# Optimization experiments

Hardware: AMD Instinct MI355X
Metric: run time of the kernel (lower is better)

Reference implementation:

```python
import jax, jax.numpy as jnp
from jax import lax

D_MODEL = 1024
BATCH = 8
SEQ = 4096
DEPTH = 2

GRID_W = 64
CTX_LEN = 256
N_MIXERS = 2
N_RWKV = (DEPTH + 1) // 2
N_ATTN = DEPTH // 2
RWKV_HEAD = 64
RWKV_HEADS = D_MODEL // RWKV_HEAD
DECAY_LORA = 64
AAA_LORA = 64
GATE_LORA = 128
GN_EPS = 64e-5
ATTN_HEAD = 64
ATTN_HEADS = D_MODEL // ATTN_HEAD
KV_HEADS = 4
KV_GROUP = ATTN_HEADS // KV_HEADS
Q_BLOCK = 128
ROPE_THETA = 10000.0
D_FF = 4 * D_MODEL
NORM_EPS = 1e-6


def rms_norm(x, gain, eps=NORM_EPS):
    xf = x.astype(jnp.float32)
    y = xf * lax.rsqrt(jnp.mean(xf * xf, -1, keepdims=True) + eps)
    return (y * gain.astype(jnp.float32)).astype(x.dtype)


def modulate(h, shift, scale):
    return h * (1 + scale) + shift


def sqrelu_mlp(h, w1, w2):
    return jnp.square(jax.nn.relu(h @ w1)) @ w2


def grid_shift(x, rows):
    b, s, d = x.shape
    q = d // 4
    g = x.reshape(b, rows, GRID_W, d)
    left = jnp.pad(g[:, :, :-1, :q], ((0, 0), (0, 0), (1, 0), (0, 0)))
    right = jnp.pad(g[:, :, 1:, q:2 * q], ((0, 0), (0, 0), (0, 1), (0, 0)))
    up = jnp.pad(g[:, :-1, :, 2 * q:3 * q], ((0, 0), (1, 0), (0, 0), (0, 0)))
    down = jnp.pad(g[:, 1:, :, 3 * q:], ((0, 0), (0, 1), (0, 0), (0, 0)))
    return jnp.concatenate([left, right, up, down], -1).reshape(b, s, d)


def seq_shift(x):
    h = x.shape[-1] // 2
    prev = jnp.pad(x[:, :-1, :h], ((0, 0), (1, 0), (0, 0)))
    nxt = jnp.pad(x[:, 1:, h:], ((0, 0), (0, 1), (0, 0)))
    return jnp.concatenate([prev, nxt], -1)


def _wkv_step(state, inp):
    r, w, k, v, kk, bvec = inp
    sa = jnp.einsum('bhvk,bhk->bhv', state, -kk)
    state = state * w[:, :, None, :] + sa[..., None] * bvec[:, :, None, :] + v[..., None] * k[:, :, None, :]
    y = jnp.einsum('bhvk,bhk->bhv', state, r)
    return state, y


def wkv_scan(r, w, k, v, kk, bvec, state0, reverse):
    seqs = tuple(jnp.swapaxes(t, 0, 1) for t in (r, w, k, v, kk, bvec))
    state, y = lax.scan(_wkv_step, state0, seqs, reverse=reverse)
    return state, jnp.swapaxes(y, 0, 1)


def _rwkv_project(h, hs, mu, wr, wk, wv, w0, w1, w2, a0, a1, a2, g1, g2, k_k, k_a):
    b, t, d = h.shape
    hf = h.astype(jnp.float32)
    xx = hs.astype(jnp.float32) - hf
    xr, xw, xk, xv, xa, xg = [hf + xx * mu[j] for j in range(6)]
    split = lambda z: z.reshape(b, t, RWKV_HEADS, RWKV_HEAD)
    r = xr @ wr
    k = xk @ wk
    v = xv @ wv
    g = jax.nn.sigmoid(xg @ g1) @ g2
    kk = split(k * k_k)
    kk = kk * lax.rsqrt(jnp.sum(kk * kk, -1, keepdims=True) + 1e-12)
    dirs = []
    for dr in range(2):
        w_log = -jax.nn.softplus(-(w0[dr] + jnp.tanh(xw @ w1[dr]) @ w2[dr])) - 0.5
        decay = jnp.exp(-jnp.exp(w_log))
        a = jax.nn.sigmoid(a0[dr] + (xa @ a1[dr]) @ a2[dr])
        k_dir = k * (1 + (a - 1) * k_a)
        dirs.append((split(decay), split(k_dir), split(a)))
    return split(r), split(v), g, kk, dirs


def _rwkv_scans(p, init_f, init_b):
    r, v, g, kk, dirs = p
    (dec_f, k_f, a_f), (dec_b, k_b, a_b) = dirs
    s_f, y_f = wkv_scan(r, dec_f, k_f, v, kk, kk * a_f, init_f, False)
    s_b, y_b = wkv_scan(r, dec_b, k_b, v, kk, kk * a_b, init_b, True)
    return s_f, s_b, y_f + y_b


def _rwkv_readout(y, p, r_k, ln_w, ln_b, wo, out_dtype):
    r, v, g, kk, dirs = p
    b, t = y.shape[:2]
    mean = jnp.mean(y, -1, keepdims=True)
    var = jnp.mean(jnp.square(y - mean), -1, keepdims=True)
    yn = ((y - mean) * lax.rsqrt(var + GN_EPS)).reshape(b, t, D_MODEL) * ln_w + ln_b
    bonus = (jnp.sum(r * dirs[0][1] * r_k, -1, keepdims=True)
             + jnp.sum(r * dirs[1][1] * r_k, -1, keepdims=True)) * v
    out = (yn + bonus.reshape(b, t, D_MODEL)) * g
    return (out @ wo).astype(out_dtype)


def rwkv_mix(h_lat, h_ctx, rows, need_ctx, mu, wr, wk, wv, wo, w0, w1, w2, a0, a1, a2, g1, g2, k_k, k_a, r_k, ln_w, ln_b):
    pw = (mu, wr, wk, wv, w0, w1, w2, a0, a1, a2, g1, g2, k_k, k_a)
    zero = jnp.zeros((h_lat.shape[0], RWKV_HEADS, RWKV_HEAD, RWKV_HEAD), jnp.float32)
    p_ctx = _rwkv_project(h_ctx, seq_shift(h_ctx), *pw)
    s_f, s_b, y_ctx = _rwkv_scans(p_ctx, zero, zero)
    p_lat = _rwkv_project(h_lat, grid_shift(h_lat, rows), *pw)
    _, _, y_lat = _rwkv_scans(p_lat, s_f, s_b)
    o_lat = _rwkv_readout(y_lat, p_lat, r_k, ln_w, ln_b, wo, h_lat.dtype)
    o_ctx = _rwkv_readout(y_ctx, p_ctx, r_k, ln_w, ln_b, wo, h_ctx.dtype) if need_ctx else None
    return o_lat, o_ctx


def rope_2d_tables(n_tokens):
    t = jnp.arange(n_tokens)
    row = (t // GRID_W).astype(jnp.float32)
    col = (t % GRID_W).astype(jnp.float32)
    half = ATTN_HEAD // 2
    freqs = ROPE_THETA ** (-jnp.arange(0, half, 2, dtype=jnp.float32) / half)
    ang = jnp.stack([row[:, None] * freqs, col[:, None] * freqs], 0)
    return jnp.cos(ang), jnp.sin(ang)


def apply_rope_2d(x, cos, sin):
    half = ATTN_HEAD // 2
    quarter = half // 2
    outs = []
    for ax in range(2):
        xa = x[..., ax * half:(ax + 1) * half]
        x1, x2 = xa[..., :quarter], xa[..., quarter:]
        c = cos[ax][None, :, None, :]
        s = sin[ax][None, :, None, :]
        outs += [x1 * c - x2 * s, x2 * c + x1 * s]
    return jnp.concatenate(outs, -1)


def attn_mix(h_lat, h_ctx, cos, sin, need_ctx, wqkv, q_norm, k_norm, wo):
    nq = ATTN_HEADS * ATTN_HEAD
    nk = KV_HEADS * ATTN_HEAD
    scale = ATTN_HEAD ** -0.5

    def project(h):
        b, t, _ = h.shape
        qkv = h @ wqkv
        q = qkv[..., :nq].reshape(b, t, ATTN_HEADS, ATTN_HEAD)
        k = qkv[..., nq:nq + nk].reshape(b, t, KV_HEADS, ATTN_HEAD)
        v = qkv[..., nq + nk:].reshape(b, t, KV_HEADS, ATTN_HEAD)
        q = rms_norm(q, q_norm).astype(jnp.float32)
        k = rms_norm(k, k_norm).astype(jnp.float32)
        return q, k, v.astype(jnp.float32)

    ql, kl, vl = project(h_lat)
    ql = apply_rope_2d(ql, cos, sin)
    kl = apply_rope_2d(kl, cos, sin)
    qc, kc, vc = project(h_ctx)
    k_all = jnp.concatenate([kl, kc], 1)
    v_all = jnp.concatenate([vl, vc], 1)
    b, s = ql.shape[:2]
    nb = s // Q_BLOCK
    qb = ql.reshape(b, nb, Q_BLOCK, KV_HEADS, KV_GROUP, ATTN_HEAD).transpose(1, 0, 2, 3, 4, 5)

    def block(q):
        sc = jnp.einsum('bqkgd,bskd->bkgqs', q, k_all) * scale
        p = jax.nn.softmax(sc, -1)
        return jnp.einsum('bkgqs,bskd->bqkgd', p, v_all)

    o = lax.map(block, qb)
    o_lat = (o.transpose(1, 0, 2, 3, 4, 5).reshape(b, s, nq) @ wo).astype(h_lat.dtype)
    o_ctx = None
    if need_ctx:
        c_len = qc.shape[1]
        qg = qc.reshape(b, c_len, KV_HEADS, KV_GROUP, ATTN_HEAD)
        p = jax.nn.softmax(jnp.einsum('bqkgd,bskd->bkgqs', qg, kc) * scale, -1)
        oc = jnp.einsum('bkgqs,bskd->bqkgd', p, vc).reshape(b, c_len, nq)
        o_ctx = (oc @ wo).astype(h_ctx.dtype)
    return o_lat, o_ctx


def setup_inputs(seed: int = 0) -> dict:
    key = jax.random.key(seed)
    ks = iter(jax.random.split(key, 48))
    D = D_MODEL
    nrm = lambda shape, std: jax.random.normal(next(ks), shape, jnp.float32) * std
    uni = lambda shape, lo, hi: jax.random.uniform(next(ks), shape, jnp.float32, lo, hi)
    qkv_w = (ATTN_HEADS + 2 * KV_HEADS) * ATTN_HEAD
    return {
        "x": nrm((BATCH, SEQ, D), 1.0),
        "c": nrm((BATCH, D), 1.0),
        "ctx": nrm((BATCH, CTX_LEN, D), 1.0),
        "c_ctx": nrm((D,), 1.0),
        "w_mod": nrm((DEPTH, D, 6 * D), 0.5 * D ** -0.5),
        "b_mod": nrm((DEPTH, 6 * D), 0.01),
        "norm_mix": 1.0 + nrm((DEPTH, D), 0.05),
        "norm_mlp": 1.0 + nrm((DEPTH, D), 0.05),
        "mlp_w1": nrm((DEPTH, D, D_FF), D ** -0.5),
        "mlp_w2": nrm((DEPTH, D_FF, D), D_FF ** -0.5),
        "rwkv_mu": uni((N_RWKV, 6, D), 0.0, 1.0),
        "rwkv_wr": nrm((N_RWKV, D, D), D ** -0.5),
        "rwkv_wk": nrm((N_RWKV, D, D), D ** -0.5),
        "rwkv_wv": nrm((N_RWKV, D, D), D ** -0.5),
        "rwkv_wo": nrm((N_RWKV, D, D), D ** -0.5),
        "rwkv_w0": uni((N_RWKV, 2, D), -4.0, 1.0),
        "rwkv_w1": nrm((N_RWKV, 2, D, DECAY_LORA), D ** -0.5),
        "rwkv_w2": nrm((N_RWKV, 2, DECAY_LORA, D), 0.5 * DECAY_LORA ** -0.5),
        "rwkv_a0": nrm((N_RWKV, 2, D), 0.1),
        "rwkv_a1": nrm((N_RWKV, 2, D, AAA_LORA), D ** -0.5),
        "rwkv_a2": nrm((N_RWKV, 2, AAA_LORA, D), 0.5 * AAA_LORA ** -0.5),
        "rwkv_g1": nrm((N_RWKV, D, GATE_LORA), D ** -0.5),
        "rwkv_g2": nrm((N_RWKV, GATE_LORA, D), GATE_LORA ** -0.5),
        "rwkv_k_k": 0.85 + nrm((N_RWKV, D), 0.05),
        "rwkv_k_a": 1.0 + nrm((N_RWKV, D), 0.05),
        "rwkv_r_k": nrm((N_RWKV, RWKV_HEADS, RWKV_HEAD), 0.1),
        "rwkv_ln_w": 1.0 + nrm((N_RWKV, D), 0.05),
        "rwkv_ln_b": nrm((N_RWKV, D), 0.01),
        "attn_wqkv": nrm((N_ATTN, D, qkv_w), D ** -0.5),
        "attn_q_norm": 1.0 + nrm((N_ATTN, ATTN_HEAD), 0.05),
        "attn_k_norm": 1.0 + nrm((N_ATTN, ATTN_HEAD), 0.05),
        "attn_wo": nrm((N_ATTN, ATTN_HEADS * ATTN_HEAD, D), (ATTN_HEADS * ATTN_HEAD) ** -0.5),
        "final_norm": 1.0 + nrm((D,), 0.05),
    }


def reference(x, c, ctx, c_ctx, w_mod, b_mod, norm_mix, norm_mlp, mlp_w1, mlp_w2,
              rwkv_mu, rwkv_wr, rwkv_wk, rwkv_wv, rwkv_wo, rwkv_w0, rwkv_w1, rwkv_w2,
              rwkv_a0, rwkv_a1, rwkv_a2, rwkv_g1, rwkv_g2, rwkv_k_k, rwkv_k_a, rwkv_r_k,
              rwkv_ln_w, rwkv_ln_b, attn_wqkv, attn_q_norm, attn_k_norm, attn_wo, final_norm):
    s = x.shape[1]
    rows = s // GRID_W
    cos, sin = rope_2d_tables(s)
    sc = jax.nn.silu(c)
    scc = jax.nn.silu(c_ctx)
    xl, xc = x, ctx
    for i in range(DEPTH):
        j = i // N_MIXERS
        need_ctx = i < DEPTH - 1
        m_l = jnp.split(sc @ w_mod[i] + b_mod[i], 6, -1)
        m_c = jnp.split(scc @ w_mod[i] + b_mod[i], 6, -1)
        h_l = modulate(rms_norm(xl, norm_mix[i]), m_l[0][:, None], m_l[1][:, None])
        h_c = modulate(rms_norm(xc, norm_mix[i]), m_c[0], m_c[1])
        if i % N_MIXERS == 0:
            o_l, o_c = rwkv_mix(h_l, h_c, rows, need_ctx, rwkv_mu[j], rwkv_wr[j], rwkv_wk[j], rwkv_wv[j], rwkv_wo[j],
                                rwkv_w0[j], rwkv_w1[j], rwkv_w2[j], rwkv_a0[j], rwkv_a1[j], rwkv_a2[j],
                                rwkv_g1[j], rwkv_g2[j], rwkv_k_k[j], rwkv_k_a[j], rwkv_r_k[j],
                                rwkv_ln_w[j], rwkv_ln_b[j])
# ... rest of the reference not shown
```

## Files before the change

kernel.hip:

```cpp
#include <hip/hip_runtime.h>
#include <hip/hip_cooperative_groups.h>
#include <cstdint>
#include <cstring>
#include <cstdio>
namespace cg = cooperative_groups;

#ifndef SINGLE_LAUNCH
#define SINGLE_LAUNCH 1
#endif

typedef unsigned short bf16_t;
typedef short bf16x8 __attribute__((ext_vector_type(8)));
typedef float f32x2 __attribute__((ext_vector_type(2)));
typedef float f32x4 __attribute__((ext_vector_type(4)));
typedef float f32x16 __attribute__((ext_vector_type(16)));
typedef __bf16 bf16x2_t __attribute__((ext_vector_type(2)));
#define DI __device__ __forceinline__

constexpr int D = 1024, NB = 8, SEQ = 4096, CTXL = 256;
constexpr int NL = NB * SEQ, NC = NB * CTXL, NT = NL + NC, DFF = 4096;
constexpr int NKEY = SEQ + CTXL;
constexpr int NTHREADS = 512;
constexpr int ROWB = 144;
constexpr int GEMM_STAGE = (256 + 128) * ROWB;
// ... 207 lines not shown
    G_LDA(At, 0, 1); G_STAGEV(G_SA(0, 0), a2, voffA);
    G_BAR; G_WAIT_L(0); G_MMA(1, 0, At, B0); G_BAR; G_SCHED;
    G_STAGEV(G_SB(0, 1), b2 + hstep, voff);
    G_WAIT_V(6); G_BAR; G_MMA(1, 1, At, B1); G_BAR;
    G_LDB(B0, 1, 0); G_SCHED; G_LDA(At, 1, 0); G_STAGEV(G_SA(0, 1), a2 + hstep, voffA);
    G_WAIT_L(8); G_BAR; G_WAIT_L(0); G_MMA(0, 0, At, B0); G_BAR; G_SCHED;
    G_LDB(B1, 1, 1); G_STAGEV(G_SB(1, 0), b3, voff);
    G_BAR; G_WAIT_L(0); G_MMA(0, 1, At, B1); G_BAR;
    G_LDA(At, 1, 1); G_STAGEV(G_SA(1, 0), a3, voffA);
    G_BAR; G_WAIT_L(0); G_MMA(1, 0, At, B0); G_BAR; G_SCHED;
    G_STAGEV(G_SB(1, 1), b3 + hstep, voff);
    G_WAIT_V(6); G_BAR; G_MMA(1, 1, At, B1); G_BAR;
  }
  { G_LDB(B0, 0, 0); G_LDA(At, 0, 0); G_STAGEV(G_SA(1, 1), cA + (size_t)(nt - 1) * kstep + hstep, voffA);
    G_BAR; G_WAIT_L(0); G_MMA(0, 0, At, B0); G_BAR;
    G_LDB(B1, 0, 1); G_BAR; G_WAIT_L(0); G_MMA(0, 1, At, B1); G_BAR;
    G_LDA(At, 0, 1); G_WAIT_V(4); G_BAR; G_WAIT_L(0); G_MMA(1, 0, At, B0); G_MMA(1, 1, At, B1); G_BAR; }
  { G_LDB(B0, 1, 0); G_LDA(At, 1, 0); G_WAIT_V(2); G_BAR; G_WAIT_L(0); G_MMA(0, 0, At, B0); G_BAR;
    G_LDB(B1, 1, 1); G_WAIT_V(0); G_BAR; G_WAIT_L(0); G_MMA(0, 1, At, B1); G_BAR;
    G_LDA(At, 1, 1); G_BAR; G_WAIT_L(0); G_MMA(1, 0, At, B0); G_MMA(1, 1, At, B1); G_BAR; }
  if (wr == 0) G_BAR;
}

DI void convert_tile(const TJob& jb, int t, char* lds) {
  float* tile = (float*)lds;
  const int tid = threadIdx.x;
  const int tk = t / jb.tiles_n, tn = t % jb.tiles_n;
  const int k0 = tk * 64, n0 = tn * 64;
  __syncthreads();
#pragma unroll
  for (int i = 0; i < 2; ++i) {
    const int idx = tid + 512 * i, row = idx >> 4, c4 = idx & 15;
    const float4 v = *(const float4*)(jb.src + (size_t)(k0 + row) * jb.N + n0 + c4 * 4);
    tile[row * 65 + c4 * 4 + 0] = v.x; tile[row * 65 + c4 * 4 + 1] = v.y; tile[row * 65 + c4 * 4 + 2] = v.z; tile[row * 65 + c4 * 4 + 3] = v.w;
  }
  __syncthreads();
  const int n = tid >> 3, kc = tid & 7;
  float v[8];
#pragma unroll
  for (int j = 0; j < 8; ++j) v[j] = tile[(kc * 8 + j) * 65 + n];
  uint4 o;
  o.x = pack2(v[0], v[1]); o.y = pack2(v[2], v[3]); o.z = pack2(v[4], v[5]); o.w = pack2(v[6], v[7]);
  *(uint4*)(jb.dst + (size_t)(n0 + n) * jb.K + k0 + kc * 8) = o;
}

DI void mod_unit(const Params& p, int mu_, char* lds) {
  const int tid = threadIdx.x;
  const int layer = mu_ / 96, cc = mu_ % 96;
  float* sc = (float*)lds;
  float* red = sc + 9 * 1024;
  __syncthreads();
  for (int i = tid; i < 9 * 1024; i += 512) {
    const int row = i >> 10, k = i & 1023;
    const float v = row < 8 ? p.c[row * 1024 + k] : p.c_ctx[k];
    sc[i] = v / (1.f + __expf(-v));
  }
  __syncthreads();
  const int kg = tid >> 6, col = tid & 63;
  const float* w = p.w_mod + (size_t)layer * 1024 * 6144 + cc * 64 + col;
  float a[9];
#pragma unroll
  for (int r = 0; r < 9; ++r) a[r] = 0.f;
#pragma unroll 4
  for (int k = kg * 128; k < kg * 128 + 128; ++k) {
    const float wv = w[(size_t)k * 6144];
#pragma unroll
    for (int r = 0; r < 9; ++r) a[r] += sc[r * 1024 + k] * wv;
  }
#pragma unroll
  for (int r = 0; r < 9; ++r) red[(kg * 9 + r) * 64 + col] = a[r];
  __syncthreads();
  for (int i = tid; i < 576; i += 512) {
    const int r = i >> 6, cl = i & 63;
    float s = 0.f;
#pragma unroll
    for (int g = 0; g < 8; ++g) s += red[(g * 9 + r) * 64 + cl];
    const int n = cc * 64 + cl;
    p.MOD[(layer * 9 + r) * 6144 + n] = s + p.b_mod[layer * 6144 + n];
  }
  __syncthreads();
}

DI void sincos_d(double a, double& s, double& c) {
  const double n = rint(a * 0.6366197723675814);
  const double r = (a - n * 1.5707963267948966) - n * 6.123233995736766e-17;
  const double r2 = r * r;
// ... 136 lines not shown
#pragma unroll
        for (int ti = 0; ti < 4; ++ti) {
          const int t = mt * 256 + wt * 64 + ti * 16 + lr;
          const int fl = wf * 64 + pp * 32 + lq * 8;
          f32x4 a = acc[2 * pp][ti], b = acc[2 * pp + 1][ti];
          if (nt == 24) {
#pragma unroll
            for (int j = 0; j < 4; ++j) { a[j] = sigmoidf_(a[j]); b[j] = sigmoidf_(b[j]); }
            store_bf8(p.L1 + (size_t)t * 384 + fl, a, b);
          } else if (nt == 25) {
#pragma unroll
            for (int j = 0; j < 4; ++j) { a[j] = tanhf_(a[j]); b[j] = tanhf_(b[j]); }
            store_bf8(p.L1 + (size_t)t * 384 + 128 + fl, a, b);
          } else {
            store_bf8(p.L1 + (size_t)t * 384 + 256 + fl, a, b);
          }
        }
    }
  }
  for (int v0 = blockIdx.x; v0 < NRKV; v0 += gridDim.x) {
    {
      const int wr = wave >> 2, wc = wave & 3;
      f32x4 acc[2][2][4][2];
      { const int mt0 = v0 / 12, rem0 = v0 % 12, j0 = rem0 >> 2, nt0 = rem0 & 3;
        gemm256_tile<true>(p.Wcat + (size_t)j0 * 1024 * 1024, p.S[3 + j0], 1024, nt0 * 256, mt0 * 256, lds, acc); }
      int lane_o = threadIdx.x & 63; asm volatile("" : "+v"(lane_o));
      int v = v0; asm volatile("" : "+s"(v));
      const int mt = v / 12, rem = v % 12, j = rem >> 2, nt = rem & 3;
      const int fr = lane_o & 15, fq = lane_o >> 4;
#pragma unroll
      for (int bj = 0; bj < 2; ++bj)
#pragma unroll
        for (int n = 0; n < 2; ++n) {
          const int t = mt * 256 + bj * 128 + wc * 32 + n * 16 + fr;
#pragma unroll
          for (int ai = 0; ai < 2; ++ai) {
            const int fh = nt * 256 + ai * 128 + wr * 64;
            if (j == 1) {
              f32x4 a[2], b[2];
              float ss = 0.f;
#pragma unroll
              for (int mp = 0; mp < 2; ++mp) {
                const int f = fh + mp * 32 + fq * 8;
                const float4 kkl = *(const float4*)(p.k_k + f), kkh = *(const float4*)(p.k_k + f + 4);
                a[mp] = acc[ai][bj][2 * mp][n]; b[mp] = acc[ai][bj][2 * mp + 1][n];
                a[mp][0] *= kkl.x; a[mp][1] *= kkl.y; a[mp][2] *= kkl.z; a[mp][3] *= kkl.w;
                b[mp][0] *= kkh.x; b[mp][1] *= kkh.y; b[mp][2] *= kkh.z; b[mp][3] *= kkh.w;
#pragma unroll
                for (int e2 = 0; e2 < 4; ++e2) ss += a[mp][e2] * a[mp][e2] + b[mp][e2] * b[mp][e2];
              }
              ss += __shfl_xor(ss, 16); ss += __shfl_xor(ss, 32);
// ... 182 lines not shown
    ST[kt] = s;
  }
  KEEP4(bU); KEEP4(vf);
}

__device__ void phase_scan(const Params& p, char* lds, bool dupout = false) {
  float* ybuf = (float*)(lds + SC_YBUF);
  const int tid = threadIdx.x, lane = tid & 63, wave = tid >> 6;
  const bool loader = tid >= 256;
  const int lt = tid & 255, ltk = lt >> 3, lch = (lt & 7) * 8;
  const int lcc = (wave >> 1) & 1, lchh = wave & 1, ltok = lane >> 2, loct = lane & 3, ch0 = lchh * 32 + loct * 8;
  const int vb = wave & 3, cc_ = lane & 15, qq = lane >> 4;
  constexpr int NG = NKEY / 32;
  for (int unit = blockIdx.x; unit < 256; unit += gridDim.x) {
    const int dir = unit & 1, h = (unit >> 1) & 15, b = unit >> 5;
    const bf16_t* Rp = p.S[0]; const bf16_t* Vp = p.S[1]; const bf16_t* Kp = p.S[2];
    bf16_t* Ap = dir ? p.S[4] : p.S[3];
    const bf16_t* Lp = dir ? p.S[5] : p.Hd;
    auto tok_of = [&](int i) -> int {
      if (i < 256) return NL + b * 256 + (dir ? 255 - i : i);
      const int s = i - 256;
      return b * 4096 + (dir ? 4095 - s : s);
    };
    uint4 raw[5];
    float nrmv = 0.f;
    float rkk[8], kac[8];
    f32x4 ST[4];
#pragma unroll
    for (int i = 0; i < 4; ++i) ST[i] = f32x4{0.f, 0.f, 0.f, 0.f};
    if (loader) {
#pragma unroll
      for (int j = 0; j < 8; ++j) { rkk[j] = 1.f / p.k_k[h * 64 + ch0 + j]; kac[j] = p.k_a[h * 64 + ch0 + j]; }
    }
    auto issue = [&](int g) {
      const int t = tok_of(g * 32 + lcc * 16 + ltok);
      const size_t off = (size_t)t * 1024 + h * 64 + ch0;
      raw[0] = *(const uint4*)(Rp + off); raw[1] = *(const uint4*)(Vp + off); raw[2] = *(const uint4*)(Kp + off);
      raw[3] = *(const uint4*)(Ap + off); raw[4] = *(const uint4*)(Lp + off);
      nrmv = p.NRM[(size_t)h * NT + t];
    };
    auto process = [&](int stage) {
      float r8[8], kk8[8], a8[8], l8[8], L[8];
      unpack_bf8(raw[0], r8); unpack_bf8(raw[2], kk8); unpack_bf8(raw[3], a8); unpack_bf8(raw[4], l8);
#pragma unroll
      for (int j = 0; j < 8; ++j) L[j] = l8[j];
#pragma unroll
      for (int d = 4; d < 64; d <<= 1) {
#pragma unroll
        for (int j = 0; j < 8; ++j) { const float o = __shfl_up(L[j], d); if (lane >= d) L[j] += o; }
      }
      float okk[8], orr[8], ob[8], ok[8], cend[8];
#pragma unroll
      for (int j = 0; j < 8; ++j) {
        const float cc = __expf(L[j]), cprev = __expf(L[j] - l8[j]), cinv = __expf(-L[j]);
        const float k = kk8[j] * nrmv * rkk[j];
        const float kd = k * (1.f + (a8[j] - 1.f) * kac[j]);
        okk[j] = kk8[j] * cprev; orr[j] = r8[j] * cc; ob[j] = kk8[j] * a8[j] * cinv; ok[j] = kd * cinv; cend[j] = cc;
      }
      char* cb = lds + stage * SC_GROUP + lcc * SC_CHUNK;
      uint4 o;
      o = make_uint4(pack2(okk[0], okk[1]), pack2(okk[2], okk[3]), pack2(okk[4], okk[5]), pack2(okk[6], okk[7])); *(uint4*)(cb + SC_KK + ltok * 144 + ch0 * 2) = o;
      o = make_uint4(pack2(orr[0], orr[1]), pack2(orr[2], orr[3]), pack2(orr[4], orr[5]), pack2(orr[6], orr[7])); *(uint4*)(cb + SC_R + ltok * 144 + ch0 * 2) = o;
      const uint4 obp = make_uint4(pack2(ob[0], ob[1]), pack2(ob[2], ob[3]), pack2(ob[4], ob[5]), pack2(ob[6], ob[7])); *(uint4*)(cb + SC_B + ltok * 144 + ch0 * 2) = obp;
      const uint4 okp = make_uint4(pack2(ok[0], ok[1]), pack2(ok[2], ok[3]), pack2(ok[4], ok[5]), pack2(ok[6], ok[7])); *(uint4*)(cb + SC_K + ltok * 144 + ch0 * 2) = okp;
      const unsigned bw[4] = {obp.x, obp.y, obp.z, obp.w}, kw[4] = {okp.x, okp.y, okp.z, okp.w}, vw[4] = {raw[1].x, raw[1].y, raw[1].z, raw[1].w};
#pragma unroll
      for (int j = 0; j < 8; ++j) {
        const int sh = (j & 1) * 16;
        *(bf16_t*)(cb + SC_BT + (ch0 + j) * 48 + ltok * 2) = (bf16_t)((bw[j >> 1] >> sh) & 0xffffu);
        *(bf16_t*)(cb + SC_KT + (ch0 + j) * 48 + ltok * 2) = (bf16_t)((kw[j >> 1] >> sh) & 0xffffu);
        *(bf16_t*)(cb + SC_VT + (ch0 + j) * 48 + ltok * 2) = (bf16_t)((vw[j >> 1] >> sh) & 0xffffu);
      }
      if (ltok == 15) {
        *(float4*)(cb + SC_CL + ch0 * 4) = make_float4(cend[0], cend[1], cend[2], cend[3]);
        *(float4*)(cb + SC_CL + ch0 * 4 + 16) = make_float4(cend[4], cend[5], cend[6], cend[7]);
      }
    };
    auto yout = [&](int g) {
      const float* yb = ybuf + (g & 1) * 2048 + ltk * 64 + lch;
      const float4 y0 = *(const float4*)yb, y1 = *(const float4*)(yb + 4);
      const int t = tok_of(g * 32 + ltk);
      uint4 o;
      o.x = pack2(y0.x, y0.y); o.y = pack2(y0.z, y0.w); o.z = pack2(y1.x, y1.y); o.w = pack2(y1.z, y1.w);
      *(uint4*)((dupout ? p.S[0] : Ap) + (size_t)t * 1024 + h * 64 + lch) = o;
    };
    __syncthreads();
    if (loader) { issue(0); process(0); issue(1); }
    __syncthreads();
    for (int g = 0; g < NG; ++g) {
      if (loader) {
        if (g >= 1) yout(g - 1);
        if (g + 1 < NG) { process((g + 1) & 1); if (g + 2 < NG) issue(g + 2); }
      } else {
        const char* gb = lds + (g & 1) * SC_GROUP;
        float* yb = ybuf + (g & 1) * 2048;
        scan_chunk(gb, yb, ST, vb, cc_, qq);
        scan_chunk(gb + SC_CHUNK, yb + 16 * 64, ST, vb, cc_, qq);
      }
      __syncthreads();
    }
    if (loader) yout(NG - 1);
    __syncthreads();
  }
}

__device__ void phase_readout(const Params& p, char* lds) {
  const int lane = threadIdx.x & 63, wave = threadIdx.x >> 6;
  const int wt = wave & 3, wf = wave >> 2, lr = lane & 15, lq = lane >> 4;
  const int total = (NT / 256) * 8;
  for (int u = blockIdx.x; u < total; u += gridDim.x) {
    const int mt = u >> 3, nt = u & 7;
    const int tok0 = mt * 256, f0 = nt * 128;
    f32x4 g[4][4];
    gemm_tile<false>(p.L1, 384, p.g2T, 128, 128, tok0, f0, lds, g, nullptr);
    const int head = nt * 2 + wf;
#pragma unroll
    for (int ti = 0; ti < 4; ++ti) {
      const int t = tok0 + wt * 64 + ti * 16 + lr;
      float y[2][8];
      float sum = 0.f;
#pragma unroll
      for (int pp = 0; pp < 2; ++pp) {
// ... 21 lines not shown
        const float4 lbl = *(const float4*)(p.ln_b + f), lbh = *(const float4*)(p.ln_b + f + 4);
        const float lw8[8] = {lwl.x, lwl.y, lwl.z, lwl.w, lwh.x, lwh.y, lwh.z, lwh.w};
        const float lb8[8] = {lbl.x, lbl.y, lbl.z, lbl.w, lbh.x, lbh.y, lbh.z, lbh.w};
        float v8[8];
        unpack_bf8(*(const uint4*)(p.S[1] + (size_t)t * 1024 + f), v8);
        f32x4 oa, ob;
#pragma unroll
        for (int j = 0; j < 4; ++j) {
          oa[j] = ((y[pp][j] - mean) * rstd * lw8[j] + lb8[j] + bon * v8[j]) * g[2 * pp][ti][j];
          ob[j] = ((y[pp][4 + j] - mean) * rstd * lw8[4 + j] + lb8[4 + j] + bon * v8[4 + j]) * g[2 * pp + 1][ti][j];
        }
        store_bf8(p.S[0] + (size_t)t * 1024 + f, oa, ob);
      }
    }
  }
}

DI void phase_gemm_resid(const Params& p, char* lds, const bf16_t* A, const bf16_t* W, int K, int ntm,
                                 const float* xin_l, const float* xin_c, const float* gate, float* dummy_out = nullptr) {
  const int lane = threadIdx.x & 63, wave = threadIdx.x >> 6;
  const int wr = wave >> 2, wc = wave & 3;
  const int total = ntm * 4;
  for (int u = blockIdx.x; u < total; u += gridDim.x) {
    const int mt = u >> 2, nt = u & 3;
    f32x4 acc[2][2][4][2];
    gemm256_tile<true>(W, A, K, nt * 256, mt * 256, lds, acc);
    int lane_o = threadIdx.x & 63; asm volatile("" : "+v"(lane_o));
    const int fr = lane_o & 15, fq = lane_o >> 4;
#pragma unroll
    for (int bj = 0; bj < 2; ++bj)
#pragma unroll
      for (int n = 0; n < 2; ++n) {
        const int t = mt * 256 + bj * 128 + wc * 32 + n * 16 + fr;
        const int bp = t < NL ? (t >> 12) : 8;
        const float* xi = t < NL ? xin_l + (size_t)t * 1024 : xin_c + (size_t)(t - NL) * 1024;
        float* xo = dummy_out ? dummy_out + (size_t)t * 1024 : (t < NL ? p.out + (size_t)t * 1024 : p.XC + (size_t)(t - NL) * 1024);
#pragma unroll
        for (int ai = 0; ai < 2; ++ai)
#pragma unroll
          for (int mp = 0; mp < 2; ++mp) {
            const int f = nt * 256 + ai * 128 + wr * 64 + mp * 32 + fq * 8;
            const float4 g0 = *(const float4*)(gate + bp * 6144 + f), g1 = *(const float4*)(gate + bp * 6144 + f + 4);
            const float4 x0 = *(const float4*)(xi + f), x1 = *(const float4*)(xi + f + 4);
            const f32x4 a = acc[ai][bj][2 * mp][n], b = acc[ai][bj][2 * mp + 1][n];
            *(float4*)(xo + f) = make_float4(x0.x + g0.x * a[0], x0.y + g0.y * a[1], x0.z + g0.z * a[2], x0.w + g0.w * a[3]);
            *(float4*)(xo + f + 4) = make_float4(x1.x + g1.x * b[0], x1.y + g1.y * b[1], x1.z + g1.z * b[2], x1.w + g1.w * b[3]);
          }
      }
  }
}

DI void phase_up(const Params& p, char* lds, const bf16_t* H, const bf16_t* W, bf16_t* U, int ntm) {
  const int lane = threadIdx.x & 63, wave = threadIdx.x >> 6;
  const int wr = wave >> 2, wc = wave & 3;
  const int total = ntm * 16;
  for (int u = blockIdx.x; u < total; u += gridDim.x) {
    const int mt = u >> 4, nt = u & 15;
    f32x4 acc[2][2][4][2];
    gemm256_tile<true>(W, H, 1024, nt * 256, mt * 256, lds, acc);
    int lane_o = threadIdx.x & 63; asm volatile("" : "+v"(lane_o));
    const int fr = lane_o & 15, fq = lane_o >> 4;
#pragma unroll
    for (int bj = 0; bj < 2; ++bj)
#pragma unroll
      for (int n = 0; n < 2; ++n) {
        const int t = mt * 256 + bj * 128 + wc * 32 + n * 16 + fr;
#pragma unroll
        for (int ai = 0; ai < 2; ++ai)
#pragma unroll
          for (int mp = 0; mp < 2; ++mp) {
            const int f = nt * 256 + ai * 128 + wr * 64 + mp * 32 + fq * 8;
            f32x4 a = acc[ai][bj][2 * mp][n], b = acc[ai][bj][2 * mp + 1][n];
#pragma unroll
            for (int j = 0; j < 4; ++j) { const float ra = fmaxf(a[j], 0.f), rb = fmaxf(b[j], 0.f); a[j] = ra * ra; b[j] = rb * rb; }
            store_bf8(U + (size_t)t * 4096 + f, a, b);
          }
      }
  }
}

__device__ void phase_qkv(const Params& p, char* lds) {
  const int lane = threadIdx.x & 63, wave = threadIdx.x >> 6;
  const int wr = wave >> 2, wc = wave & 3;
  const int total = (NT / 256) * 6;
  bf16_t* Q = p.S[0]; bf16_t* KA = p.S[1]; bf16_t* VT = p.S[2];
  for (int u = blockIdx.x; u < total; u += gridDim.x) {
    const int mt = u / 6, nt = u % 6;
    if (mt >= NL / 256 && nt < 4) continue;
    f32x4 acc[2][2][4][2];
    gemm256_tile<false>(p.wqkvT, p.S[5], 1024, nt * 256, mt * 256, lds, acc);
    int lane_o = threadIdx.x & 63; asm volatile("" : "+v"(lane_o));
    const int fr = lane_o & 15, fq = lane_o >> 4;
#pragma unroll
    for (int bj = 0; bj < 2; ++bj)
#pragma unroll
      for (int n = 0; n < 2; ++n) {
        const int t = mt * 256 + bj * 128 + wc * 32 + n * 16 + fr;
        const bool lat = t < NL;
        const int b = lat ? (t >> 12) : ((t - NL) >> 8);
        const int key = lat ? (t & 4095) : 4096 + ((t - NL) & 255);
#pragma unroll
        for (int ai = 0; ai < 2; ++ai) {
          const int hh = ai * 2 + wr;
          asm volatile("" ::: "memory");
          if (nt < 5) {
            float ss = 0.f;
#pragma unroll
            for (int m = 0; m < 4; ++m)
#pragma unroll
              for (int j = 0; j < 4; ++j) ss += acc[ai][bj][m][n][j] * acc[ai][bj][m][n][j];
// ... 34 lines not shown
            for (int m = 0; m < 4; ++m)
#pragma unroll
              for (int j = 0; j < 4; ++j) {
                const int d = m * 16 + fq * 4 + j;
                const unsigned pk = pack2(acc[ai][bj][m][n][j], 0.f);
                VT[((size_t)(b * 4 + hh) * 64 + d) * NKEY + key] = (bf16_t)(pk & 0xffffu);
              }
          }
        }
      }
  }
}

__device__ void phase_attn(const Params& p, char* lds) {
  const int tid = threadIdx.x, lane = tid & 63, wave = tid >> 6;
  const int l31 = lane & 31, lh = lane >> 5;
  const int srow = tid >> 3, sch = tid & 7;
  const bf16_t* Q = p.S[0]; const bf16_t* KA = p.S[1]; const bf16_t* VT = p.S[2]; bf16_t* O = p.S[3];
  float gq = 0.f, gk = 0.f;
  for (int i = 0; i < 64; ++i) { gq = fmaxf(gq, fabsf(p.q_norm[i])); gk = fmaxf(gk, fabsf(p.k_norm[i])); }
  const float M2 = 8.f * gq * gk * 1.4426950408889634f;
  constexpr int NKT = NKEY / 64;
  constexpr int AST = 2 * 64 * ROWB;
  for (int u = blockIdx.x; u < 2048; u += gridDim.x) {
    const int qb = u & 15, head = (u >> 4) & 15, b = u >> 8, kvh = head >> 2;
    const bf16_t* Kg = KA + (size_t)(b * 4 + kvh) * NKEY * 64;
    const bf16_t* Vg = VT + (size_t)(b * 4 + kvh) * 64 * NKEY;
    const int tq = b * 4096 + qb * 256 + wave * 32 + l31;
    bf16x8 qf[4];
#pragma unroll
    for (int s = 0; s < 4; ++s) qf[s] = *(const bf16x8*)(Q + (size_t)tq * 1024 + head * 64 + s * 16 + lh * 8);
    f32x16 o0, o1;
#pragma unroll
    for (int i = 0; i < 16; ++i) { o0[i] = 0.f; o1[i] = 0.f; }
    float lsum = 0.f;
    uint4 kreg, vreg;
    auto gload = [&](int kt) {
      kreg = *(const uint4*)(Kg + (size_t)(kt * 64 + srow) * 64 + sch * 8);
      vreg = *(const uint4*)(Vg + (size_t)srow * NKEY + kt * 64 + sch * 8);
    };
    auto lwrite = [&](int st) {
      *(uint4*)(lds + st * AST + srow * ROWB + sch * 16) = kreg;
      *(uint4*)(lds + st * AST + 64 * ROWB + srow * ROWB + sch * 16) = vreg;
    };
    gload(0);
    __syncthreads();
    lwrite(0);
    __syncthreads();
    for (int kt = 0; kt < NKT; ++kt) {
      if (kt + 1 < NKT) gload(kt + 1);
      const char* ksm = lds + (kt & 1) * AST;
      const char* vsm = ksm + 64 * ROWB;
      f32x16 sT[2];
#pragma unroll
      for (int k2 = 0; k2 < 2; ++k2) {
#pragma unroll
        for (int i = 0; i < 16; ++i) sT[k2][i] = -M2;
#pragma unroll
        for (int s = 0; s < 4; ++s) {
          const bf16x8 kf = *(const bf16x8*)(ksm + (k2 * 32 + l31) * ROWB + s * 32 + lh * 16);
          sT[k2] = MFMA32(kf, qf[s], sT[k2]);
        }
      }
#pragma unroll
      for (int k2 = 0; k2 < 2; ++k2)
#pragma unroll
        for (int i = 0; i < 16; ++i) { const float pv = __builtin_amdgcn_exp2f(sT[k2][i]); lsum += pv; sT[k2][i] = pv; }
#pragma unroll
      for (int k2 = 0; k2 < 2; ++k2)
#pragma unroll
        for (int s2 = 0; s2 < 2; ++s2) {
          uint4 pk;
          pk.x = pack2(sT[k2][8 * s2 + 0], sT[k2][8 * s2 + 1]); pk.y = pack2(sT[k2][8 * s2 + 2], sT[k2][8 * s2 + 3]);
          pk.z = pack2(sT[k2][8 * s2 + 4], sT[k2][8 * s2 + 5]); pk.w = pack2(sT[k2][8 * s2 + 6], sT[k2][8 * s2 + 7]);
          const bf16x8 pf = __builtin_bit_cast(bf16x8, pk);
          const int koff = (k2 * 32 + 16 * s2 + 4 * lh) * 2;
          {
            const uint2 lo = *(const uint2*)(vsm + l31 * ROWB + koff), hi = *(const uint2*)(vsm + l31 * ROWB + koff + 16);
            const uint4 vv = make_uint4(lo.x, lo.y, hi.x, hi.y);
            o0 = MFMA32(__builtin_bit_cast(bf16x8, vv), pf, o0);
          }
          {
            const uint2 lo = *(const uint2*)(vsm + (32 + l31) * ROWB + koff), hi = *(const uint2*)(vsm + (32 + l31) * ROWB + koff + 16);
            const uint4 vv = make_uint4(lo.x, lo.y, hi.x, hi.y);
            o1 = MFMA32(__builtin_bit_cast(bf16x8, vv), pf, o1);
          }
        }
      if (kt + 1 < NKT) lwrite((kt + 1) & 1);
      __syncthreads();
    }
    lsum += __shfl_xor(lsum, 32);
    const float inv = 1.f / lsum;
#pragma unroll
    for (int g = 0; g < 4; ++g) {
      const int d0 = 8 * g + 4 * lh;
      store_bf4(O + (size_t)tq * 1024 + head * 64 + d0, o0[4 * g] * inv, o0[4 * g + 1] * inv, o0[4 * g + 2] * inv, o0[4 * g + 3] * inv);
      store_bf4(O + (size_t)tq * 1024 + head * 64 + 32 + d0, o1[4 * g] * inv, o1[4 * g + 1] * inv, o1[4 * g + 2] * inv, o1[4 * g + 3] * inv);
    }
  }
}

#define XB_TMO      128
#define XB_XCNT(j)  (256  + 64 * (j))
#define XB_XSUB(j)  (1280 + 64 * (j))
#define XB_XGEN(j)  (2304 + 64 * (j))
#define XB_TOP      3328
#define XB_TOPGEN   3392
#define XCD_BAR_WORDS 3456
#define XB_SPIN_CAP (1u << 18)
#define LAS __attribute__((address_space(3)))

__device__ __forceinline__ unsigned xb_ld(unsigned* p)              { return __hip_atomic_load(p, __ATOMIC_RELAXED, __HIP_MEMORY_SCOPE_AGENT); }
__device__ __forceinline__ unsigned xb_add(unsigned* p, unsigned v) { return __hip_atomic_fetch_add(p, v, __ATOMIC_RELAXED, __HIP_MEMORY_SCOPE_AGENT); }
__device__ __forceinline__ unsigned xb_xcc_id() { return (unsigned)__builtin_amdgcn_s_getreg((3 << 11) | 20) & 0xFu; }
#define XB_SPIN(cond, bar) do { unsigned _sp = 0; while (cond) { __builtin_amdgcn_s_sleep(1); \
    if ((++_sp & 255u) == 0u) { if (xb_ld(&(bar)[XB_TMO])) break; if (_sp > XB_SPIN_CAP) { atomicAdd(&(bar)[XB_TMO], 1u); break; } } } } while (0)

struct XcdBarrier {
    unsigned* bar; unsigned x;
    volatile LAS unsigned* st;
// ... 54 lines not shown
  switch (ph) {
    case 0: phase0(p, lds); break;
    case 1: norm_mod_phase(p.x, p.ctx, p.norm_mix, mod0, 0, 1, p.Hd, NT); break;
    case 2: phase_proj(p, lds); break;
    case 20: phase_mix(p); break;
    case 3: phase_prep(p, lds); break;
    case 4: phase_scan(p, lds); break;
    case 5: phase_readout(p, lds); break;
    case 6: phase_gemm_resid(p, lds, p.S[0], p.woT, 1024, NT / 256, p.x, p.ctx, mod0 + 2 * 1024); break;
    case 7: norm_mod_phase(p.out, p.XC, p.norm_mlp, mod0, 3, 4, p.S[5], NT); break;
    case 8: phase_up(p, lds, p.S[5], p.w1T[0], p.S[0], NT / 256); break;
    case 9: phase_gemm_resid(p, lds, p.S[0], p.w2T[0], 4096, NT / 256, p.out, p.XC, mod0 + 5 * 1024); break;
    case 10: norm_mod_phase(p.out, p.XC, p.norm_mix + 1024, mod1, 0, 1, p.S[5], NT); break;
    case 11: phase_qkv(p, lds); break;
    case 12: phase_attn(p, lds); break;
    case 13: phase_gemm_resid(p, lds, p.S[3], p.awoT, 1024, NL / 256, p.out, p.XC, mod1 + 2 * 1024); break;
    case 14: norm_mod_phase(p.out, p.XC, p.norm_mlp + 1024, mod1, 3, 4, p.S[5], NL); break;
    case 15: phase_up(p, lds, p.S[5], p.w1T[1], p.S[0], NL / 256); break;
    case 16: phase_gemm_resid(p, lds, p.S[0], p.w2T[1], 4096, NL / 256, p.out, p.XC, mod1 + 5 * 1024); break;
    case 17: final_norm_phase(p); break;
  }
}
constexpr int NPHASE = 18;

__global__ void __launch_bounds__(NTHREADS) phase_kernel(Params p, int ph) {
  extern __shared__ __attribute__((aligned(16))) char lds[];
  run_phase(p, ph, lds);
}

__global__ void __launch_bounds__(NTHREADS) mega_kernel(Params p) {
  extern __shared__ __attribute__((aligned(16))) char lds[];
  cg::grid_group grid = cg::this_grid();
  volatile LAS unsigned* st = (volatile LAS unsigned*)(LAS char*)(lds + 131072);
  if (threadIdx.x == 0) { st[0] = 0u; st[1] = 0u; }
  if (blockIdx.x == 0) for (int i = threadIdx.x; i < XCD_BAR_WORDS; i += NTHREADS) p.BAR[i] = 0u;
  __syncthreads();
  run_phase(p, 0, lds);
  grid.sync();
  const XcdBarrier xb = xcd_barrier_post(p.BAR, st);
#ifndef DUP
#define DUP -1
#endif
#define PH(n) run_phase(p, n, lds); xcd_barrier(xb); if (DUP == n) { if (n == 4) phase_scan(p, lds, true); else if (n == 9) phase_gemm_resid(p, lds, p.S[0], p.w2T[0], 4096, NT / 256, p.out, p.XC, p.MOD + 5 * 1024, (float*)p.S[4]); else run_phase(p, n, lds); xcd_barrier(xb); } if (DUP == 100) { xcd_barrier(xb); }
  PH(1) PH(20) PH(2) PH(3) PH(4) PH(5) PH(6) PH(7) PH(8) PH(9) PH(10) PH(11) PH(12) PH(13) PH(14) PH(15) PH(16)
  run_phase(p, 17, lds);
}

extern "C" void kernel_launch(void* const* d_in, const int* in_sizes, int n_in, void* d_out, int out_size, void* d_ws, size_t ws_size, hipStream_t stream) {
  Params p;
  memset(&p, 0, sizeof(p));
  const float* const* in = (const float* const*)d_in;
// ... 36 lines not shown
  job(p.wv, p.Wcat + (size_t)2048 * 1024, 1024, 1024);
  job(p.g1, p.Wcat + (size_t)3072 * 1024, 1024, 128);
  job(p.w1, p.Wcat + (size_t)3200 * 1024, 1024, 64);
  job(p.w1 + 65536, p.Wcat + (size_t)3264 * 1024, 1024, 64);
  job(p.a1, p.Wcat + (size_t)3328 * 1024, 1024, 64);
  job(p.a1 + 65536, p.Wcat + (size_t)3392 * 1024, 1024, 64);
  job(p.a2, p.L2w, 64, 1024);
  job(p.a2 + 65536, p.L2w + 65536, 64, 1024);
  job(p.w2, p.L2w + 2 * 65536, 64, 1024);
  job(p.w2 + 65536, p.L2w + 3 * 65536, 64, 1024);
  job(p.g2, p.g2T, 128, 1024);
  job(p.wo, p.woT, 1024, 1024);
  job(p.mlp_w1, p.w1T[0], 1024, 4096);
  job(p.mlp_w1 + (size_t)4096 * 1024, p.w1T[1], 1024, 4096);
  job(p.mlp_w2, p.w2T[0], 4096, 1024);
  job(p.mlp_w2 + (size_t)4096 * 1024, p.w2T[1], 4096, 1024);
  job(p.wqkv, p.wqkvT, 1024, 1536);
  job(p.awo, p.awoT, 1024, 1024);
  p.njobs = nj; p.total_tiles = tiles;

  static int grid_blocks = 0;
  if (!grid_blocks) {
    (void)hipFuncSetAttribute((const void*)mega_kernel, hipFuncAttributeMaxDynamicSharedMemorySize, LDS_BYTES);
    (void)hipFuncSetAttribute((const void*)phase_kernel, hipFuncAttributeMaxDynamicSharedMemorySize, LDS_BYTES);
    int dev = 0, cus = 0, per_cu = 0;
    (void)hipGetDevice(&dev);
    (void)hipDeviceGetAttribute(&cus, hipDeviceAttributeMultiprocessorCount, dev);
    if (hipOccupancyMaxActiveBlocksPerMultiprocessor(&per_cu, (const void*)mega_kernel, NTHREADS, LDS_BYTES) != hipSuccess || per_cu < 1) per_cu = 1;
    if (cus <= 0) cus = 256;
    grid_blocks = cus * per_cu;
    (void)hipGetLastError();
  }
#if SINGLE_LAUNCH
  void* args[] = {&p};
  hipError_t e = hipLaunchCooperativeKernel((const void*)mega_kernel, dim3(grid_blocks), dim3(NTHREADS), args, LDS_BYTES, stream);
  if (e != hipSuccess) fprintf(stderr, "cooperative launch failed: %s (grid %d)\n", hipGetErrorString(e), grid_blocks);
#else
  for (int ph = 0; ph < NPHASE; ++ph) hipLaunchKernelGGL(phase_kernel, dim3(grid_blocks), dim3(NTHREADS), LDS_BYTES, stream, p, ph);
#endif
}
```

Baseline: 3.816 ms.

## Remap GEMM tiles per XCD, double query rows per attention unit, unroll scan

Adds an XCD-aware tile_map so each chiplet works on contiguous groups of M tiles, aiming for better L2 reuse of weights and activations across the RWKV, MLP, residual and QKV GEMMs. The attention phase now has each wave handle two 32-query blocks, so one LDS-staged K/V tile feeds twice the MFMA work, at the cost of more registers. The RWKV scan loop is manually unrolled by two with separate register sets for prefetch, and the modulation loop unroll is raised. The unused multi-launch fallback path is removed.

```diff
diff --git a/kernel.hip b/kernel.hip
--- a/kernel.hip
+++ b/kernel.hip
@@ -253,6 +253,12 @@
   if (wr == 0) G_BAR;
 }
 
+DI void tile_map(int L, int total, int ntm, int ntn, int& mt, int& nt) {
+  const int q = total >> 3, r = total & 7, xcd = L & 7, off = L >> 3;
+  const int id = (xcd < r ? xcd * (q + 1) : r * (q + 1) + (xcd - r) * q) + off;
+  const int nig = 8 * ntn, g = id / nig, w = id % nig, fm = g * 8, gsz = min(ntm - fm, 8);
+  mt = fm + w % gsz; nt = w / gsz;
+}
 DI void convert_tile(const TJob& jb, int t, char* lds) {
   float* tile = (float*)lds;
   const int tid = threadIdx.x;
@@ -292,7 +298,7 @@
   float a[9];
 #pragma unroll
   for (int r = 0; r < 9; ++r) a[r] = 0.f;
-#pragma unroll 4
+#pragma unroll 16
   for (int k = kg * 128; k < kg * 128 + 128; ++k) {
     const float wv = w[(size_t)k * 6144];
 #pragma unroll
@@ -475,11 +481,11 @@
     {
       const int wr = wave >> 2, wc = wave & 3;
       f32x4 acc[2][2][4][2];
-      { const int mt0 = v0 / 12, rem0 = v0 % 12, j0 = rem0 >> 2, nt0 = rem0 & 3;
+      { int mt0, rem0; tile_map(v0, NRKV, NT / 256, 12, mt0, rem0); const int j0 = rem0 >> 2, nt0 = rem0 & 3;
         gemm256_tile<true>(p.Wcat + (size_t)j0 * 1024 * 1024, p.S[3 + j0], 1024, nt0 * 256, mt0 * 256, lds, acc); }
       int lane_o = threadIdx.x & 63; asm volatile("" : "+v"(lane_o));
       int v = v0; asm volatile("" : "+s"(v));
-      const int mt = v / 12, rem = v % 12, j = rem >> 2, nt = rem & 3;
+      int mt, rem; tile_map(v, NRKV, NT / 256, 12, mt, rem); const int j = rem >> 2, nt = rem & 3;
       const int fr = lane_o & 15, fq = lane_o >> 4;
 #pragma unroll
       for (int bj = 0; bj < 2; ++bj)
@@ -708,8 +714,8 @@
       const int s = i - 256;
       return b * 4096 + (dir ? 4095 - s : s);
     };
-    uint4 raw[5];
-    float nrmv = 0.f;
+    uint4 rawA[5], rawB[5];
+    float nrmA = 0.f, nrmB = 0.f;
     float rkk[8], kac[8];
     f32x4 ST[4];
 #pragma unroll
@@ -718,14 +724,14 @@
 #pragma unroll
       for (int j = 0; j < 8; ++j) { rkk[j] = 1.f / p.k_k[h * 64 + ch0 + j]; kac[j] = p.k_a[h * 64 + ch0 + j]; }
     }
-    auto issue = [&](int g) {
+    auto issue = [&](int g, uint4 (&rw)[5], float& nv) {
       const int t = tok_of(g * 32 + lcc * 16 + ltok);
       const size_t off = (size_t)t * 1024 + h * 64 + ch0;
-      raw[0] = *(const uint4*)(Rp + off); raw[1] = *(const uint4*)(Vp + off); raw[2] = *(const uint4*)(Kp + off);
-      raw[3] = *(const uint4*)(Ap + off); raw[4] = *(const uint4*)(Lp + off);
-      nrmv = p.NRM[(size_t)h * NT + t];
+      rw[0] = *(const uint4*)(Rp + off); rw[1] = *(const uint4*)(Vp + off); rw[2] = *(const uint4*)(Kp + off);
+      rw[3] = *(const uint4*)(Ap + off); rw[4] = *(const uint4*)(Lp + off);
+      nv = p.NRM[(size_t)h * NT + t];
     };
-    auto process = [&](int stage) {
+    auto process = [&](int stage, const uint4 (&raw)[5], const float nrmv) {
       float r8[8], kk8[8], a8[8], l8[8], L[8];
       unpack_bf8(raw[0], r8); unpack_bf8(raw[2], kk8); unpack_bf8(raw[3], a8); unpack_bf8(raw[4], l8);
 #pragma unroll
@@ -771,19 +777,31 @@
       *(uint4*)((dupout ? p.S[0] : Ap) + (size_t)t * 1024 + h * 64 + lch) = o;
     };
     __syncthreads();
-    if (loader) { issue(0); process(0); issue(1); }
+    if (loader) { issue(0, rawA, nrmA); issue(1, rawB, nrmB); process(0, rawA, nrmA); issue(2, rawA, nrmA); }
     __syncthreads();
-    for (int g = 0; g < NG; ++g) {
+    for (int g = 0; g < NG; g += 2) {
       if (loader) {
         if (g >= 1) yout(g - 1);
-        if (g + 1 < NG) { process((g + 1) & 1); if (g + 2 < NG) issue(g + 2); }
+        if (g + 1 < NG) { process(1, rawB, nrmB); if (g + 3 < NG) issue(g + 3, rawB, nrmB); }
       } else {
-        const char* gb = lds + (g & 1) * SC_GROUP;
-        float* yb = ybuf + (g & 1) * 2048;
+        const char* gb = lds;
+        float* yb = ybuf;
         scan_chunk(gb, yb, ST, vb, cc_, qq);
         scan_chunk(gb + SC_CHUNK, yb + 16 * 64, ST, vb, cc_, qq);
       }
       __syncthreads();
+      if (g + 1 < NG) {
+        if (loader) {
+          yout(g);
+          if (g + 2 < NG) { process(0, rawA, nrmA); if (g + 4 < NG) issue(g + 4, rawA, nrmA); }
+        } else {
+          const char* gb = lds + SC_GROUP;
+          float* yb = ybuf + 2048;
+          scan_chunk(gb, yb, ST, vb, cc_, qq);
+          scan_chunk(gb + SC_CHUNK, yb + 16 * 64, ST, vb, cc_, qq);
+        }
+        __syncthreads();
+      }
     }
     if (loader) yout(NG - 1);
     __syncthreads();
@@ -851,7 +869,7 @@
   const int wr = wave >> 2, wc = wave & 3;
   const int total = ntm * 4;
   for (int u = blockIdx.x; u < total; u += gridDim.x) {
-    const int mt = u >> 2, nt = u & 3;
+    int mt, nt; tile_map(u, total, ntm, 4, mt, nt);
     f32x4 acc[2][2][4][2];
     gemm256_tile<true>(W, A, K, nt * 256, mt * 256, lds, acc);
     int lane_o = threadIdx.x & 63; asm volatile("" : "+v"(lane_o));
@@ -884,7 +902,7 @@
   const int wr = wave >> 2, wc = wave & 3;
   const int total = ntm * 16;
   for (int u = blockIdx.x; u < total; u += gridDim.x) {
-    const int mt = u >> 4, nt = u & 15;
+    int mt, nt; tile_map(u, total, ntm, 16, mt, nt);
     f32x4 acc[2][2][4][2];
     gemm256_tile<true>(W, H, 1024, nt * 256, mt * 256, lds, acc);
     int lane_o = threadIdx.x & 63; asm volatile("" : "+v"(lane_o));
@@ -914,7 +932,7 @@
   const int total = (NT / 256) * 6;
   bf16_t* Q = p.S[0]; bf16_t* KA = p.S[1]; bf16_t* VT = p.S[2];
   for (int u = blockIdx.x; u < total; u += gridDim.x) {
-    const int mt = u / 6, nt = u % 6;
+    int mt, nt; tile_map(u, total, NT / 256, 6, mt, nt);
     if (mt >= NL / 256 && nt < 4) continue;
     f32x4 acc[2][2][4][2];
     gemm256_tile<false>(p.wqkvT, p.S[5], 1024, nt * 256, mt * 256, lds, acc);
@@ -995,80 +1013,97 @@
   const float M2 = 8.f * gq * gk * 1.4426950408889634f;
   constexpr int NKT = NKEY / 64;
   constexpr int AST = 2 * 64 * ROWB;
-  for (int u = blockIdx.x; u < 2048; u += gridDim.x) {
-    const int qb = u & 15, head = (u >> 4) & 15, b = u >> 8, kvh = head >> 2;
+  for (int u = blockIdx.x; u < 1024; u += gridDim.x) {
+    const int qb = u & 7, head = (u >> 3) & 15, b = u >> 7, kvh = head >> 2;
     const bf16_t* Kg = KA + (size_t)(b * 4 + kvh) * NKEY * 64;
     const bf16_t* Vg = VT + (size_t)(b * 4 + kvh) * 64 * NKEY;
-    const int tq = b * 4096 + qb * 256 + wave * 32 + l31;
-    bf16x8 qf[4];
-#pragma unroll
-    for (int s = 0; s < 4; ++s) qf[s] = *(const bf16x8*)(Q + (size_t)tq * 1024 + head * 64 + s * 16 + lh * 8);
-    f32x16 o0, o1;
-#pragma unroll
-    for (int i = 0; i < 16; ++i) { o0[i] = 0.f; o1[i] = 0.f; }
-    float lsum = 0.f;
+    const int tq0 = b * 4096 + qb * 512 + wave * 64 + l31;
+    bf16x8 qf[2][4];
+#pragma unroll
+    for (int blk = 0; blk < 2; ++blk)
+#pragma unroll
+      for (int s = 0; s < 4; ++s) qf[blk][s] = *(const bf16x8*)(Q + (size_t)(tq0 + blk * 32) * 1024 + head * 64 + s * 16 + lh * 8);
+    f32x16 o[2][2];
+#pragma unroll
+    for (int blk = 0; blk < 2; ++blk)
+#pragma unroll
+      for (int dt = 0; dt < 2; ++dt)
+#pragma unroll
+        for (int i = 0; i < 16; ++i) o[blk][dt][i] = 0.f;
+    float lsum[2] = {0.f, 0.f};
     uint4 kreg, vreg;
-    auto gload = [&](int kt) {
-      kreg = *(const uint4*)(Kg + (size_t)(kt * 64 + srow) * 64 + sch * 8);
-      vreg = *(const uint4*)(Vg + (size_t)srow * NKEY + kt * 64 + sch * 8);
-    };
-    auto lwrite = [&](int st) {
-      *(uint4*)(lds + st * AST + srow * ROWB + sch * 16) = kreg;
-      *(uint4*)(lds + st * AST + 64 * ROWB + srow * ROWB + sch * 16) = vreg;
-    };
-    gload(0);
     __syncthreads();
-    lwrite(0);
-    __syncthreads();
-    for (int kt = 0; kt < NKT; ++kt) {
-      if (kt + 1 < NKT) gload(kt + 1);
-      const char* ksm = lds + (kt & 1) * AST;
-      const char* vsm = ksm + 64 * ROWB;
-      f32x16 sT[2];
-#pragma unroll
-      for (int k2 = 0; k2 < 2; ++k2) {
-#pragma unroll
-        for (int i = 0; i < 16; ++i) sT[k2][i] = -M2;
-#pragma unroll
-        for (int s = 0; s < 4; ++s) {
-          const bf16x8 kf = *(const bf16x8*)(ksm + (k2 * 32 + l31) * ROWB + s * 32 + lh * 16);
-          sT[k2] = MFMA32(kf, qf[s], sT[k2]);
-        }
-      }
-#pragma unroll
-      for (int k2 = 0; k2 < 2; ++k2)
-#pragma unroll
-        for (int i = 0; i < 16; ++i) { const float pv = __builtin_amdgcn_exp2f(sT[k2][i]); lsum += pv; sT[k2][i] = pv; }
-#pragma unroll
-      for (int k2 = 0; k2 < 2; ++k2)
-#pragma unroll
-        for (int s2 = 0; s2 < 2; ++s2) {
-          uint4 pk;
-          pk.x = pack2(sT[k2][8 * s2 + 0], sT[k2][8 * s2 + 1]); pk.y = pack2(sT[k2][8 * s2 + 2], sT[k2][8 * s2 + 3]);
-          pk.z = pack2(sT[k2][8 * s2 + 4], sT[k2][8 * s2 + 5]); pk.w = pack2(sT[k2][8 * s2 + 6], sT[k2][8 * s2 + 7]);
-          const bf16x8 pf = __builtin_bit_cast(bf16x8, pk);
-          const int koff = (k2 * 32 + 16 * s2 + 4 * lh) * 2;
-          {
-            const uint2 lo = *(const uint2*)(vsm + l31 * ROWB + koff), hi = *(const uint2*)(vsm + l31 * ROWB + koff + 16);
-            const uint4 vv = make_uint4(lo.x, lo.y, hi.x, hi.y);
-            o0 = MFMA32(__builtin_bit_cast(bf16x8, vv), pf, o0);
+    for (int kt = -1; kt < NKT; ++kt) {
+      const bool more = kt + 1 < NKT;
+      if (more) {
+        kreg = *(const uint4*)(Kg + (size_t)((kt + 1) * 64 + srow) * 64 + sch * 8);
+        vreg = *(const uint4*)(Vg + (size_t)srow * NKEY + (kt + 1) * 64 + sch * 8);
+      }
+      if (kt >= 0) {
+        const char* ksm = lds + (kt & 1) * AST;
+        const char* vsm = ksm + 64 * ROWB;
+        f32x16 sT[2][2];
+#pragma unroll
+        for (int blk = 0; blk < 2; ++blk)
+#pragma unroll
+          for (int k2 = 0; k2 < 2; ++k2)
+#pragma unroll
+            for (int i = 0; i < 16; ++i) sT[blk][k2][i] = -M2;
+#pragma unroll
+        for (int k2 = 0; k2 < 2; ++k2)
+#pragma unroll
+          for (int s = 0; s < 4; ++s) {
+            const bf16x8 kf = *(const bf16x8*)(ksm + (k2 * 32 + l31) * ROWB + s * 32 + lh * 16);
+            sT[0][k2] = MFMA32(kf, qf[0][s], sT[0][k2]);
+            sT[1][k2] = MFMA32(kf, qf[1][s], sT[1][k2]);
           }
-          {
-            const uint2 lo = *(const uint2*)(vsm + (32 + l31) * ROWB + koff), hi = *(const uint2*)(vsm + (32 + l31) * ROWB + koff + 16);
-            const uint4 vv = make_uint4(lo.x, lo.y, hi.x, hi.y);
-            o1 = MFMA32(__builtin_bit_cast(bf16x8, vv), pf, o1);
+#pragma unroll
+        for (int blk = 0; blk < 2; ++blk)
+#pragma unroll
+          for (int k2 = 0; k2 < 2; ++k2)
+#pragma unroll
+            for (int i = 0; i < 16; ++i) { const float pv = __builtin_amdgcn_exp2f(sT[blk][k2][i]); lsum[blk] += pv; sT[blk][k2][i] = pv; }
+#pragma unroll
+        for (int k2 = 0; k2 < 2; ++k2)
+#pragma unroll
+          for (int s2 = 0; s2 < 2; ++s2) {
+            bf16x8 pf[2];
+#pragma unroll
+            for (int blk = 0; blk < 2; ++blk) {
+              uint4 pk;
+              pk.x = pack2(sT[blk][k2][8 * s2 + 0], sT[blk][k2][8 * s2 + 1]); pk.y = pack2(sT[blk][k2][8 * s2 + 2], sT[blk][k2][8 * s2 + 3]);
+              pk.z = pack2(sT[blk][k2][8 * s2 + 4], sT[blk][k2][8 * s2 + 5]); pk.w = pack2(sT[blk][k2][8 * s2 + 6], sT[blk][k2][8 * s2 + 7]);
+              pf[blk] = __builtin_bit_cast(bf16x8, pk);
+            }
+            const int koff = (k2 * 32 + 16 * s2 + 4 * lh) * 2;
+#pragma unroll
+            for (int dt = 0; dt < 2; ++dt) {
+              const uint2 lo = *(const uint2*)(vsm + (dt * 32 + l31) * ROWB + koff), hi = *(const uint2*)(vsm + (dt * 32 + l31) * ROWB + koff + 16);
+              const bf16x8 vv = __builtin_bit_cast(bf16x8, make_uint4(lo.x, lo.y, hi.x, hi.y));
+              o[0][dt] = MFMA32(vv, pf[0], o[0][dt]);
+              o[1][dt] = MFMA32(vv, pf[1], o[1][dt]);
+            }
           }
-        }
-      if (kt + 1 < NKT) lwrite((kt + 1) & 1);
+      }
+      if (more) {
+        const int st = (kt + 1) & 1;
+        *(uint4*)(lds + st * AST + srow * ROWB + sch * 16) = kreg;
+        *(uint4*)(lds + st * AST + 64 * ROWB + srow * ROWB + sch * 16) = vreg;
+      }
       __syncthreads();
     }
-    lsum += __shfl_xor(lsum, 32);
-    const float inv = 1.f / lsum;
-#pragma unroll
-    for (int g = 0; g < 4; ++g) {
-      const int d0 = 8 * g + 4 * lh;
-      store_bf4(O + (size_t)tq * 1024 + head * 64 + d0, o0[4 * g] * inv, o0[4 * g + 1] * inv, o0[4 * g + 2] * inv, o0[4 * g + 3] * inv);
-      store_bf4(O + (size_t)tq * 1024 + head * 64 + 32 + d0, o1[4 * g] * inv, o1[4 * g + 1] * inv, o1[4 * g + 2] * inv, o1[4 * g + 3] * inv);
+#pragma unroll
+    for (int blk = 0; blk < 2; ++blk) {
+      float ls = lsum[blk];
+      ls += __shfl_xor(ls, 32);
+      const float inv = 1.f / ls;
+      const int tq = tq0 + blk * 32;
+#pragma unroll
+      for (int g = 0; g < 4; ++g) {
+        const int d0 = 8 * g + 4 * lh;
+        store_bf4(O + (size_t)tq * 1024 + head * 64 + d0, o[blk][0][4 * g] * inv, o[blk][0][4 * g + 1] * inv, o[blk][0][4 * g + 2] * inv, o[blk][0][4 * g + 3] * inv);
+        store_bf4(O + (size_t)tq * 1024 + head * 64 + 32 + d0, o[blk][1][4 * g] * inv, o[blk][1][4 * g + 1] * inv, o[blk][1][4 * g + 2] * inv, o[blk][1][4 * g + 3] * inv);
+      }
     }
   }
 }
@@ -1169,11 +1204,6 @@
   }
 }
 constexpr int NPHASE = 18;
-
-__global__ void __launch_bounds__(NTHREADS) phase_kernel(Params p, int ph) {
-  extern __shared__ __attribute__((aligned(16))) char lds[];
-  run_phase(p, ph, lds);
-}
 
 __global__ void __launch_bounds__(NTHREADS) mega_kernel(Params p) {
   extern __shared__ __attribute__((aligned(16))) char lds[];
@@ -1256,7 +1286,6 @@
   static int grid_blocks = 0;
   if (!grid_blocks) {
     (void)hipFuncSetAttribute((const void*)mega_kernel, hipFuncAttributeMaxDynamicSharedMemorySize, LDS_BYTES);
-    (void)hipFuncSetAttribute((const void*)phase_kernel, hipFuncAttributeMaxDynamicSharedMemorySize, LDS_BYTES);
     int dev = 0, cus = 0, per_cu = 0;
     (void)hipGetDevice(&dev);
     (void)hipDeviceGetAttribute(&cus, hipDeviceAttributeMultiprocessorCount, dev);
@@ -1265,11 +1294,7 @@
     grid_blocks = cus * per_cu;
     (void)hipGetLastError();
   }
-#if SINGLE_LAUNCH
   void* args[] = {&p};
   hipError_t e = hipLaunchCooperativeKernel((const void*)mega_kernel, dim3(grid_blocks), dim3(NTHREADS), args, LDS_BYTES, stream);
   if (e != hipSuccess) fprintf(stderr, "cooperative launch failed: %s (grid %d)\n", hipGetErrorString(e), grid_blocks);
-#else
-  for (int ph = 0; ph < NPHASE; ++ph) hipLaunchKernelGGL(phase_kernel, dim3(grid_blocks), dim3(NTHREADS), LDS_BYTES, stream, p, ph);
-#endif
-}
+}
```

New measurement: 3.556 ms. 6.8% less time.
